# Performance work log

Measured on AMD Instinct MI355X. Metric: run time of the kernel, lower is better.

## Reference

```python
"""Hybrid decoder trunk: DEPTH post-norm (DeepNorm) layers, each a single mixer sub-layer made of
parallel head groups (Hymba-style) that all read the same residual stream x:
  A) forgetting attention (FoX): 8 heads x 128, softmax logits + cumulative log forget-gate bias
  B) short gated convolution (LFM2 style): B * causal_dwconv3(C * h)
  C) multi-scale causal pooling (PoolFormer style): 4 channel groups, trailing means over 2/4/8/16
     positions minus the token, per-group linear map, per-channel scale
Every branch is multiplied by a SiLU gate of its own width (Mamba-block widening); branch outputs
are concatenated over head groups and passed through one output projection.
  x <- LayerNorm(alpha * x + W_out concat[...])
Inputs : x (BATCH, SEQ, D_MODEL) float32 plus per-layer parameters stacked on a leading DEPTH axis.
Output : (BATCH, SEQ, D_MODEL).
"""
import jax, jax.numpy as jnp
from jax import lax

D_MODEL = 2048
BATCH = 8
SEQ = 4096
DEPTH = 4

MIX_W = D_MODEL
ATT_W = MIX_W // 2
HEAD_DIM = 128
N_ATT_HEADS = ATT_W // HEAD_DIM
CONV_W = MIX_W // 4
CONV_TAPS = 3
POOL_W = MIX_W - ATT_W - CONV_W
POOL_WINDOWS = (2, 4, 8, 16)
POOL_GROUP = POOL_W // len(POOL_WINDOWS)
Q_BLOCK = 128
LN_EPS = 1e-5
DEEPNORM_ALPHA = (2 * DEPTH) ** 0.25
DEEPNORM_BETA = (8 * DEPTH) ** -0.25

IN_WIDTHS = (ATT_W, ATT_W, ATT_W, ATT_W, N_ATT_HEADS,
             CONV_W, CONV_W, CONV_W, CONV_W, POOL_W, POOL_W)
IN_W = sum(IN_WIDTHS)
IN_SPLITS = tuple(sum(IN_WIDTHS[:i + 1]) for i in range(len(IN_WIDTHS) - 1))


def layer_norm(x, g, b):
    x32 = x.astype(jnp.float32)
    mu = jnp.mean(x32, axis=-1, keepdims=True)
    var = jnp.mean(jnp.square(x32 - mu), axis=-1, keepdims=True)
    return ((x32 - mu) * lax.rsqrt(var + LN_EPS) * g + b).astype(x.dtype)


def forgetting_attention(q, k, v, fg_logit, b_f):
    """q, k, v: (B, S, H, Dh); fg_logit: (B, S, H); b_f: (H,). Returns (B, S, H*Dh)."""
    b, s, h, dh = q.shape
    nb = s // Q_BLOCK
    log_f = jax.nn.log_sigmoid(fg_logit.astype(jnp.float32) + b_f.astype(jnp.float32))
    cum = jnp.cumsum(log_f, axis=1)
    cum_k = jnp.transpose(cum, (0, 2, 1))
    q_blocks = q.reshape(b, nb, Q_BLOCK, h, dh).transpose(1, 0, 2, 3, 4)
    c_blocks = cum.reshape(b, nb, Q_BLOCK, h).transpose(1, 0, 3, 2)
    k_pos = jnp.arange(s)
    scale = HEAD_DIM ** -0.5

    def block(args):
        qb, cb, i = args
        logits = jnp.einsum('bqhd,bkhd->bhqk', qb, k).astype(jnp.float32) * scale
        logits = logits + cb[..., None] - cum_k[:, :, None, :]
        q_pos = i * Q_BLOCK + jnp.arange(Q_BLOCK)
        causal = k_pos[None, :] <= q_pos[:, None]
        logits = jnp.where(causal, logits, -jnp.inf)
        p = jax.nn.softmax(logits, axis=-1).astype(v.dtype)
        return jnp.einsum('bhqk,bkhd->bqhd', p, v)

    out = lax.map(block, (q_blocks, c_blocks, jnp.arange(nb)))
    return out.transpose(1, 0, 2, 3, 4).reshape(b, s, h * dh)


def short_conv_mixer(gate_b, gate_c, h, conv_w):
    """B * causal_depthwise_conv3(C * h); all (B, S, CONV_W); conv_w: (CONV_TAPS, CONV_W)."""
    s = h.shape[1]
    u = gate_c * h
    up = jnp.pad(u, ((0, 0), (CONV_TAPS - 1, 0), (0, 0)))
    y = conv_w[0] * up[:, 0:s]
    for j in range(1, CONV_TAPS):
        y = y + conv_w[j] * up[:, j:j + s]
    return gate_b * y


def multiscale_pool_mixer(u, pool_w, pool_scale):
    """u: (B, S, POOL_W); pool_w: (G, PG, PG); pool_scale: (POOL_W,)."""
    s = u.shape[1]
    u32 = u.astype(jnp.float32)
    cs = jnp.pad(jnp.cumsum(u32, axis=1), ((0, 0), (1, 0), (0, 0)))
    t1 = jnp.arange(1, s + 1, dtype=jnp.float32)
    outs = []
    for g, w in enumerate(POOL_WINDOWS):
        sl = slice(g * POOL_GROUP, (g + 1) * POOL_GROUP)
        csg = cs[:, :, sl]
        lagged = jnp.pad(csg[:, :s - w + 1], ((0, 0), (w - 1, 0), (0, 0)))
        count = jnp.minimum(t1, float(w))
        mean = (csg[:, 1:] - lagged) / count[None, :, None]
        z = (mean - u32[:, :, sl]).astype(u.dtype)
        outs.append(jnp.einsum('bsc,cd->bsd', z, pool_w[g]))
    return jnp.concatenate(outs, axis=-1) * pool_scale


def setup_inputs(seed: int = 0) -> dict:
    key = jax.random.key(seed)
    ks = jax.random.split(key, 10)
    x = jax.random.normal(ks[0], (BATCH, SEQ, D_MODEL), jnp.float32)
    w_in = jax.random.normal(ks[1], (DEPTH, D_MODEL, IN_W), jnp.float32) * D_MODEL ** -0.5
    b_f = jax.random.uniform(ks[2], (DEPTH, N_ATT_HEADS), jnp.float32, 1.0, 4.0)
    conv_w = jax.random.normal(ks[3], (DEPTH, CONV_TAPS, CONV_W), jnp.float32) * CONV_TAPS ** -0.5
    pool_w = jax.random.normal(ks[4], (DEPTH, len(POOL_WINDOWS), POOL_GROUP, POOL_GROUP),
                               jnp.float32) * POOL_GROUP ** -0.5
    pool_scale = 1.0 + 0.1 * jax.random.normal(ks[5], (DEPTH, POOL_W), jnp.float32)
    w_out = jax.random.normal(ks[6], (DEPTH, MIX_W, D_MODEL), jnp.float32) * (
        MIX_W ** -0.5 * DEEPNORM_BETA)
    ln_g = 1.0 + 0.1 * jax.random.normal(ks[7], (DEPTH, D_MODEL), jnp.float32)
    ln_b = 0.02 * jax.random.normal(ks[8], (DEPTH, D_MODEL), jnp.float32)
    return {"x": x, "w_in": w_in, "b_f": b_f, "conv_w": conv_w, "pool_w": pool_w,
            "pool_scale": pool_scale, "w_out": w_out, "ln_g": ln_g, "ln_b": ln_b}


def reference(x, w_in, b_f, conv_w, pool_w, pool_scale, w_out, ln_g, ln_b):
    b, s, _ = x.shape
    for l in range(DEPTH):
        proj = jnp.einsum('bsd,de->bse', x, w_in[l])
        (q, k, v, g_att, fg, c_b, c_c, c_h, g_conv, p_u, g_pool) = jnp.split(
            proj, IN_SPLITS, axis=-1)
        heads = (b, s, N_ATT_HEADS, HEAD_DIM)
        y_att = forgetting_attention(q.reshape(heads), k.reshape(heads), v.reshape(heads),
                                     fg, b_f[l]) * jax.nn.silu(g_att)
        y_conv = short_conv_mixer(c_b, c_c, c_h, conv_w[l]) * jax.nn.silu(g_conv)
        y_pool = multiscale_pool_mixer(p_u, pool_w[l], pool_scale[l]) * jax.nn.silu(g_pool)
        y = jnp.concatenate([y_att, y_conv, y_pool], axis=-1)
        y = jnp.einsum('bse,ed->bsd', y, w_out[l])
        x = layer_norm(DEEPNORM_ALPHA * x + y, ln_g[l], ln_b[l])
    return x
```

## Files before the change

### kernel.hip

```cpp
#include <hip/hip_runtime.h>
#include <hip/hip_bf16.h>
#include <hip/hip_cooperative_groups.h>
#include <cstdio>
#include <cstdint>
namespace cg = cooperative_groups;

#ifndef MK_MULTI_LAUNCH
#define MK_MULTI_LAUNCH 0
#endif

namespace pg8 {
#define PG8_LAS __attribute__((address_space(3)))
typedef unsigned short bf16_t;
typedef short bf16x8 __attribute__((ext_vector_type(8)));
typedef float f32x4 __attribute__((ext_vector_type(4)));
typedef unsigned u32x4 __attribute__((ext_vector_type(4)));
constexpr int BM = 256, BK = 64, HALF = 128, HTB = HALF * BK * 2  , STAGE_BYTES = 8 * HTB, NXCD = 8, WGM = 8;

__host__ __device__ __forceinline__ int lds_byte(int r, int c) { const int st = (r >> 4) * 2 + (c >> 5), rr = r & 15, cc = c & 31, ob = rr * 64 + cc * 2; return st * 1024 + (ob ^ (((ob >> 9) & 1) << 5)); }
__host__ __device__ __forceinline__ void stage_rc(int b, int& R, int& C) { const int st = b / 1024, sb = b % 1024, swz = sb ^ (((sb >> 9) & 1) << 5); R = (st >> 1) * 16 + swz / 64; C = (st & 1) * 32 + (swz % 64) / 2; }
__host__ __device__ __forceinline__ int perm32(int rho) { const int n = rho >> 4, i = rho & 15; return 8 * (i >> 2) + 4 * n + (i & 3); }

struct Unit { int pm, pn; };
struct Gemm { const bf16_t* A; const bf16_t* Bt; int M, N, K; };
// ... 115 lines not shown
            PG8_WAIT_V(8); PG8_WAIT_L(0); PG8_BAR; PG8_MMA(1, 0, At, B0); PG8_MMA(1, 1, At, B1); PG8_BAR; PG8_SCHED;
            PG8_LDB(B0, 1, 0); PG8_LDB(B1, 1, 1); PG8_SCHED; PG8_LDA(At, 1, 0); PG8_STAGE(PG8_SA(0, 1), a2 + hstep, voffA);
            PG8_WAIT_V(8); PG8_WAIT_L(0); PG8_BAR; PG8_MMA(0, 0, At, B0); PG8_MMA(0, 1, At, B1); PG8_BAR; PG8_SCHED;
            PG8_LDA(At, 1, 1); PG8_STAGE(PG8_SB(1, 0), b3, voffB); PG8_STAGE(PG8_SB(1, 1), b3 + hstep, voffB); PG8_STAGE(PG8_SA(1, 0), a3, voffA);
            PG8_WAIT_V(8); PG8_WAIT_L(0); PG8_BAR; PG8_MMA(1, 0, At, B0); PG8_MMA(1, 1, At, B1); PG8_BAR; PG8_SCHED;
            } else {
            PG8_LDB(B0, 0, 0); PG8_SCHED; PG8_LDA(At, 0, 0); PG8_STAGE(PG8_SA(1, 1), a1 + hstep, voffA);
            PG8_WAIT_L(8); PG8_BAR; PG8_WAIT_L(0); PG8_MMA(0, 0, At, B0); PG8_BAR; PG8_SCHED;
            PG8_LDB(B1, 0, 1); PG8_STAGE(PG8_SB(0, 0), b2, voffB);
            PG8_BAR; PG8_WAIT_L(0); PG8_MMA(0, 1, At, B1); PG8_BAR;
            PG8_LDA(At, 0, 1); PG8_STAGE(PG8_SA(0, 0), a2, voffA);
            PG8_BAR; PG8_WAIT_L(0); PG8_MMA(1, 0, At, B0); PG8_BAR; PG8_SCHED;
            PG8_STAGE(PG8_SB(0, 1), b2 + hstep, voffB);
            PG8_WAIT_V(6); PG8_BAR; PG8_MMA(1, 1, At, B1); PG8_BAR;
            PG8_LDB(B0, 1, 0); PG8_SCHED; PG8_LDA(At, 1, 0); PG8_STAGE(PG8_SA(0, 1), a2 + hstep, voffA);
            PG8_WAIT_L(8); PG8_BAR; PG8_WAIT_L(0); PG8_MMA(0, 0, At, B0); PG8_BAR; PG8_SCHED;
            PG8_LDB(B1, 1, 1); PG8_STAGE(PG8_SB(1, 0), b3, voffB);
            PG8_BAR; PG8_WAIT_L(0); PG8_MMA(0, 1, At, B1); PG8_BAR;
            PG8_LDA(At, 1, 1); PG8_STAGE(PG8_SA(1, 0), a3, voffA);
            PG8_BAR; PG8_WAIT_L(0); PG8_MMA(1, 0, At, B0); PG8_BAR; PG8_SCHED;
            PG8_STAGE(PG8_SB(1, 1), b3 + hstep, voffB);
            PG8_WAIT_V(6); PG8_BAR; PG8_MMA(1, 1, At, B1); PG8_BAR;
            }
        }
        if constexpr (ALIGN_EPI) { if (wr == 0) PG8_BAR; }
        if constexpr (!Epi::AFTER_DRAIN) { E(acc, cur, wr, wc, fr, fq); S.done(cur); }
        if (!has_next) break;
#pragma unroll
        for (int a = 0; a < 2; ++a)
#pragma unroll
            for (int b = 0; b < 2; ++b)
#pragma unroll
                for (int m = 0; m < 4; ++m)
#pragma unroll
                    for (int n = 0; n < 2; ++n) acc[a][b][m][n] = (f32x4){0.f, 0.f, 0.f, 0.f};
        cur = nxt; cA = nA; cB = nB; ++ui;
        if constexpr (ALIGN_EPI) { if (wr == 1) PG8_BAR; }
    }
    PG8_WAIT_V(0);
    if constexpr (!ALIGN_EPI) { if (wr == 0) PG8_BAR; }
    PG8_BAR;
    if constexpr (Epi::AFTER_DRAIN) { E.fused(acc, cur, wr, wc, fr, fq, lds, wid, lane); S.done(cur); }
#undef PG8_SA
#undef PG8_SB
#undef PG8_STAGE
#undef PG8_LDA
#undef PG8_LDB
#undef PG8_MMA
#undef PG8_WAIT_V
#undef PG8_WAIT_L
#undef PG8_BAR
#undef PG8_SCHED
}
}

namespace att {
constexpr int D = 128, NW = 8, QBLK = 32, KVBLK = 64, QB = NW * QBLK;
constexpr int SHM_V = KVBLK * D * 2, SHM_K = KVBLK * D * 2;
constexpr int LDP = 7168, LDO = 2048;
constexpr float SCALE = 0.08838834764831845f; constexpr float THR = 8.f; constexpr bool WSKIP = false;
constexpr int KB_OFF = 2 * SHM_V + 2 * SHM_K + NW * 64 * 4;
constexpr int SCAN_OFF = KB_OFF + 4096 * 4;
constexpr int OST_OFF = SCAN_OFF + 64;
constexpr int ATT_LDS = OST_OFF + NW * QBLK * D * 2;
using bf16 = __hip_bfloat16;
typedef short bf16x8 __attribute__((ext_vector_type(8)));
typedef short s16x4 __attribute__((ext_vector_type(4)));
typedef float f32x16 __attribute__((ext_vector_type(16)));
typedef float f32x4 __attribute__((ext_vector_type(4)));
typedef unsigned u32x4 __attribute__((ext_vector_type(4)));
template <class A, class Bt> struct same_t { static constexpr bool v = false; };
template <class A> struct same_t<A, A> { static constexpr bool v = true; };
#define KSWZ(row, colB) ((row) * 256 + ((colB) ^ (((row) & 7) << 4)))
#define SBAR() __builtin_amdgcn_sched_barrier(0)
__device__ __forceinline__ int v_st(int k, int c) { const int kk = (k & ~0xC) | ((k & 4) << 1) | ((k & 8) >> 1); return ((kk >> 3) * 4 + (c >> 5)) * 512 + ((kk & 7) * 32 + (c & 31)) * 2; }
__device__ __forceinline__ int v_rd_base(int lane) { return ((lane & 3) << 3) | (((lane >> 2) & 3) << 6) | (((lane >> 4) & 1) << 5) | (((lane >> 5) & 1) << 8); }
constexpr int v_rd_off(int d0, int ks, int half) { return d0 * 512 + ks * 4096 + half * 2048; }
__device__ __forceinline__ int crow(int r, int hi) { return (r & 3) + 8 * (r >> 2) + 4 * hi; }
__device__ __forceinline__ unsigned cvtpk(float lo, float hi) {
    unsigned r; asm volatile("v_cvt_pk_bf16_f32 %0, %1, %2" : "=v"(r) : "v"(lo), "v"(hi)); return r;
}
__device__ __forceinline__ bf16x8 pack8(f32x4 a, f32x4 b) {
    u32x4 w = {cvtpk(a[0], a[1]), cvtpk(a[2], a[3]), cvtpk(b[0], b[1]), cvtpk(b[2], b[3])};
    return *reinterpret_cast<bf16x8*>(&w);
}
template <class T> __device__ __forceinline__ bf16x8 load8(const T* p) {
    if constexpr (same_t<T, float>::v) { return pack8(*(const f32x4*)p, *(const f32x4*)(p + 4)); }
    else { return *reinterpret_cast<const bf16x8*>(p); }
}
__device__ __forceinline__ void mask_tile(f32x16& p0, f32x16& p1, int dq, unsigned W) {
    const float NEG = -__builtin_inff();
#pragma unroll
    for (int r = 0; r < 16; ++r) {
        const int c = (r & 3) + 8 * (r >> 2);
        if ((unsigned)(dq - c) >= W) p0[r] = NEG;
        if ((unsigned)(dq - c - 32) >= W) p1[r] = NEG;
    }
}
__device__ __forceinline__ void partialSM(f32x16& p0, f32x16& p1, float& m_reg, float& mn, float& alpha) {
    float pmax = p0[0]; for (int r = 1; r < 16; ++r) pmax = fmaxf(pmax, p0[r]); for (int r = 0; r < 16; ++r) pmax = fmaxf(pmax, p1[r]);
    { auto rr = __builtin_amdgcn_permlane32_swap(__float_as_uint(pmax), __float_as_uint(pmax), false, false);
      pmax = fmaxf(__uint_as_float(rr[0]), __uint_as_float(rr[1])); }
    constexpr float C2 = 1.4426950408889634f * SCALE;
    if (__builtin_expect(__all((pmax - m_reg) * SCALE <= THR), 1)) { mn = m_reg; alpha = 1.f; }
    else { mn = fmaxf(m_reg, pmax); alpha = __builtin_amdgcn_exp2f((m_reg - mn) * C2); m_reg = mn; }
    const float mnL = -mn * C2;
    for (int r = 0; r < 16; ++r) p0[r] = fmaf(p0[r], C2, mnL); for (int r = 0; r < 16; ++r) p1[r] = fmaf(p1[r], C2, mnL);
    for (int r = 0; r < 16; ++r) p0[r] = __builtin_amdgcn_exp2f(p0[r]);
}
__device__ __forceinline__ void finishSM(f32x16& p0, f32x16& p1, float alpha, float& l_reg, bf16x8& pa0, bf16x8& pa1, bf16x8& pa2, bf16x8& pa3) {
    for (int r = 0; r < 16; ++r) p1[r] = __builtin_amdgcn_exp2f(p1[r]);
    float ps = 0; for (int r = 0; r < 16; ++r) ps += p0[r]; for (int r = 0; r < 16; ++r) ps += p1[r];
    { auto rr = __builtin_amdgcn_permlane32_swap(__float_as_uint(ps), __float_as_uint(ps), false, false);
      ps = __uint_as_float(rr[0]) + __uint_as_float(rr[1]); }
    l_reg = l_reg * alpha + ps;
#define PK4(P, B_, OUT) do { unsigned a0 = cvtpk(P[B_+0], P[B_+1]), a1 = cvtpk(P[B_+2], P[B_+3]);                          \
        unsigned b0 = cvtpk(P[B_+4], P[B_+5]), b1 = cvtpk(P[B_+6], P[B_+7]);                                             \
        auto r0 = __builtin_amdgcn_permlane32_swap(a0, b0, false, false); auto r1 = __builtin_amdgcn_permlane32_swap(a1, b1, false, false); \
        u32x4 w = {r0[0], r1[0], r0[1], r1[1]}; OUT = *reinterpret_cast<bf16x8*>(&w); } while (0)
    PK4(p0, 0, pa0); PK4(p0, 8, pa1); PK4(p1, 0, pa2); PK4(p1, 8, pa3);
#undef PK4
}
template <int KB, bool SK>
__device__ __forceinline__ void qkt(f32x16& p0, f32x16& p1, const char* K_lds, int r32, int hi, const bf16x8* qr, bool act) {
    if (SK && !act) { const float NEG = -__builtin_inff();
#pragma unroll
        for (int r = 0; r < 16; ++r) { p0[r] = NEG; p1[r] = NEG; } return; }
    p0 = f32x16{}; p1 = f32x16{};
    const char* kb[4];
#pragma unroll
    for (int dd = 0; dd < 4; ++dd) kb[dd] = K_lds + KB * SHM_K + KSWZ(r32, (dd * 16 + hi * 8) * 2);
#pragma unroll
    for (int d0 = 0; d0 < 8; ++d0) { const char* a = kb[d0 & 3] + (d0 >> 2) * 128;
        bf16x8 b0 = *reinterpret_cast<const bf16x8*>(a);
        bf16x8 b1 = *reinterpret_cast<const bf16x8*>(a + 32 * 256);
        p0 = __builtin_amdgcn_mfma_f32_32x32x16_bf16(b0, qr[d0], p0, 0, 0, 0);
        p1 = __builtin_amdgcn_mfma_f32_32x32x16_bf16(b1, qr[d0], p1, 0, 0, 0); }
}
template <int VB, bool SK>
__device__ __forceinline__ void pv_tile(f32x16* o, int vb0, bf16x8 pa0, bf16x8 pa1, bf16x8 pa2, bf16x8 pa3, bool act) {
    if (SK && !act) return;
#define TRRD(dst, off) asm volatile("ds_read_b64_tr_b16 %0, %1 offset:%2" : "=&v"(dst) : "v"(vb0), "i"(off) : "memory")
#define PV_D0(d0) do { s16x4 l0, l1, l2, l3, h0, h1, h2, h3; constexpr int b_ = VB * SHM_V + v_rd_off(d0, 0, 0);     \
        TRRD(l0, b_); TRRD(h0, b_ + 2048); TRRD(l1, b_ + 4096); TRRD(h1, b_ + 6144); TRRD(l2, b_ + 8192); TRRD(h2, b_ + 10240); TRRD(l3, b_ + 12288); TRRD(h3, b_ + 14336); \
        asm volatile("s_waitcnt lgkmcnt(0)" ::: "memory"); SBAR();                 \
        o[d0] = __builtin_amdgcn_mfma_f32_32x32x16_bf16(pa0, (bf16x8){l0[0], l0[1], l0[2], l0[3], h0[0], h0[1], h0[2], h0[3]}, o[d0], 0, 0, 0);   \
        o[d0] = __builtin_amdgcn_mfma_f32_32x32x16_bf16(pa1, (bf16x8){l1[0], l1[1], l1[2], l1[3], h1[0], h1[1], h1[2], h1[3]}, o[d0], 0, 0, 0);   \
        o[d0] = __builtin_amdgcn_mfma_f32_32x32x16_bf16(pa2, (bf16x8){l2[0], l2[1], l2[2], l2[3], h2[0], h2[1], h2[2], h2[3]}, o[d0], 0, 0, 0);   \
        o[d0] = __builtin_amdgcn_mfma_f32_32x32x16_bf16(pa3, (bf16x8){l3[0], l3[1], l3[2], l3[3], h3[0], h3[1], h3[2], h3[3]}, o[d0], 0, 0, 0); } while (0)
    PV_D0(0); PV_D0(1); PV_D0(2); PV_D0(3);
#undef PV_D0
#undef TRRD
}
template <class TIn>
__device__ __forceinline__ void fox_block(const TIn* Qp, const TIn* Kp, const TIn* Vp, const TIn* Gp, TIn* Op, int P0, char* lds) {
    int tid = threadIdx.x; asm volatile("" : "+v"(tid));
    const int wid = __builtin_amdgcn_readfirstlane(tid >> 6), lane = tid & 63, r32 = lane & 31, hi = lane >> 5;
    const int NT = (P0 + QB) / KVBLK;
    const int qlo = P0 + wid * QBLK, qm = qlo + r32 - 4 * hi;
    char* V_lds = lds; char* K_lds = lds + 2 * SHM_V;
    float* ws = (float*)(lds + 2 * SHM_V + 2 * SHM_K) + wid * 64; float* li_l = ws, * al_l = ws + 32;
    const float* kbl = (const float*)(lds + KB_OFF) + 4 * hi;
    const int sr = tid >> 4, sc = (tid & 15) * 8, vst0 = v_st(sr, sc), vst1 = v_st(32 + sr, sc), kws = KSWZ(sr, sc * 2);
    const unsigned vo0 = (unsigned)(sr * LDP + sc) * 2u, vo1 = vo0 + 32u * LDP * 2u;
    const int vb0 = (int)(uintptr_t)V_lds + v_rd_base(lane);
    bf16x8 qr[8];
    { const char* qb_ = (const char*)(Qp + (size_t)(wid * QBLK) * LDP) + (unsigned)(r32 * LDP + hi * 8) * 2u;
#pragma unroll
      for (int d0 = 0; d0 < 8; ++d0) qr[d0] = *(const bf16x8*)(qb_ + d0 * 32); }
    bf16x8 s0, s1;
#define LD2(p, t) do { const char* b_ = (const char*)((p) + (size_t)(t) * KVBLK * LDP); s0 = *(const bf16x8*)(b_ + vo0); s1 = *(const bf16x8*)(b_ + vo1); } while (0)
#define WRK(bf) do { *(bf16x8*)(K_lds + (bf) * SHM_K + kws) = s0; *(bf16x8*)(K_lds + (bf) * SHM_K + kws + 32 * 256) = s1; } while (0)
#define WRV(bf) do { *(bf16x8*)(V_lds + (bf) * SHM_V + vst0) = s0; *(bf16x8*)(V_lds + (bf) * SHM_V + vst1) = s1; } while (0)
#define KBASE(t) ((t) * KVBLK)
#define ADDB(P0_, P1_, t) do { const f32x4* kb4_ = (const f32x4*)(kbl + KBASE(t)); _Pragma("unroll") for (int g_ = 0; g_ < 4; ++g_) { const f32x4 a_ = kb4_[2 * g_], b_ = kb4_[8 + 2 * g_]; \
        _Pragma("unroll") for (int e_ = 0; e_ < 4; ++e_) { P0_[4 * g_ + e_] += a_[e_]; P1_[4 * g_ + e_] += b_[e_]; } } } while (0)
#define RESC(a) do { if (__any((a) < 1.f)) { if (hi == 0) al_l[r32] = (a); asm volatile("s_waitcnt lgkmcnt(0)" ::: "memory");              \
                     for (int d_ = 0; d_ < 4; ++d_) for (int r = 0; r < 16; ++r) o[d_][r] *= al_l[crow(r, hi)]; } } while (0)
    LD2(Kp, 0); WRK(0); LD2(Vp, 0); WRV(0);
    __syncthreads();
    float m_reg = -1e30f, l_reg = 0; f32x16 o[4] = {};
#define STEP(t, B_, NB_) do { const bool more_ = (t) + 1 < NT;                                                                \
        if (more_) LD2(Kp, (t) + 1);                                                                                          \
        f32x16 p0, p1; SBAR(); qkt<B_, false>(p0, p1, K_lds, r32, hi, qr, true); SBAR();                                      \
        if (more_) { WRK(NB_); LD2(Vp, (t) + 1); }                                                                            \
        ADDB(p0, p1, (t));                                                                                                    \
        if (KBASE(t) + KVBLK - 1 > qlo) mask_tile(p0, p1, qm - KBASE(t), 1u << 30);                                           \
        float mn_, al_; partialSM(p0, p1, m_reg, mn_, al_); RESC(al_);                                                        \
        bf16x8 pa0, pa1, pa2, pa3; finishSM(p0, p1, al_, l_reg, pa0, pa1, pa2, pa3); SBAR();                                  \
        pv_tile<B_, false>(o, vb0, pa0, pa1, pa2, pa3, true);                                                                 \
        if (more_) WRV(NB_);                                                                                                  \
        __syncthreads(); } while (0)
#pragma unroll 1
    for (int t = 0; t < NT; t += 2) { STEP(t, 0, 1); STEP(t + 1, 1, 0); }
    if (hi == 0) li_l[r32] = l_reg; asm volatile("s_waitcnt lgkmcnt(0)" ::: "memory");
    float rli[16];
#pragma unroll
    for (int r = 0; r < 16; ++r) rli[r] = __builtin_amdgcn_rcpf(li_l[crow(r, hi)]);
    {
        unsigned short* stg = (unsigned short*)(lds + OST_OFF) + wid * (QBLK * D);
#pragma unroll
        for (int r = 0; r < 16; ++r) { const int orow = crow(r, hi);
#pragma unroll
            for (int d0 = 0; d0 < 4; ++d0) { const float v = o[d0][r] * rli[r]; stg[orow * D + d0 * 32 + r32] = (unsigned short)(cvtpk(v, 0.f) & 0xffffu); } }
        asm volatile("s_waitcnt lgkmcnt(0)" ::: "memory");
        const unsigned go = (unsigned)((lane >> 4) * LDP + (lane & 15) * 8) * 2u, oo = (unsigned)((lane >> 4) * LDO + (lane & 15) * 8) * 2u, so = (unsigned)((lane >> 4) * D + (lane & 15) * 8);
#pragma unroll
        for (int i = 0; i < 8; ++i) {
            const u32x4 ov = *(const u32x4*)(stg + i * 4 * D + so);
            const u32x4 gv = *(const u32x4*)((const char*)(Gp + (size_t)(wid * QBLK + i * 4) * LDP) + go);
            u32x4 w;
#pragma unroll
            for (int e = 0; e < 4; ++e) w[e] = cvtpk(__uint_as_float(ov[e] << 16) * __uint_as_float(gv[e] << 16), __uint_as_float(ov[e] & 0xffff0000u) * __uint_as_float(gv[e] & 0xffff0000u));
            *(u32x4*)((char*)(Op + (size_t)(wid * QBLK + i * 4) * LDO) + oo) = w;
            if (i & 1) asm volatile("" ::: "memory"); }
    }
    __syncthreads();
#undef LD2
#undef WRK
#undef WRV
#undef KBASE
#undef ADDB
#undef RESC
#undef STEP
}
}

constexpr int DM = 2048, NBATCH = 8, SEQ = 4096, DEPTH = 4, MTOK = NBATCH * SEQ, NHEAD = 8;
constexpr int INW = 7176, PJ = 7168;
constexpr int C_Q = 0, C_K = 1024, C_V = 2048, C_GA = 3072, C_CB = 4096, C_CC = 4608, C_CH = 5120, C_GC = 5632, C_PU = 6144, C_GP = 6656;
constexpr int Y_ATT = 0, Y_CONV = 1024, Y_POOL = 1536;
constexpr float LN_EPS = 1e-5f;
constexpr float ALPHA = 1.6817928305074290f;
constexpr size_t MiB = 1u << 20;
constexpr size_t WS_WIN = 0, WS_WOUT = 112 * MiB, WS_WFG = 144 * MiB, WS_PWT = 145 * MiB, WS_LF = 146 * MiB, WS_XN = 148 * MiB, WS_PROJ = 276 * MiB, WS_Y = 724 * MiB, WS_END = 852 * MiB;
constexpr int LDS_BYTES = 155648;
static_assert(att::ATT_LDS <= LDS_BYTES, "LDS map");
constexpr int NWAVES = 8;

typedef unsigned short bf16u;
typedef float f32x4 __attribute__((ext_vector_type(4)));
typedef unsigned u32x4 __attribute__((ext_vector_type(4)));
typedef unsigned u32x2 __attribute__((ext_vector_type(2)));
typedef short bf16x8 __attribute__((ext_vector_type(8)));
#define LAS __attribute__((address_space(3)))
__device__ __forceinline__ unsigned pk2(float lo, float hi) { unsigned r; asm volatile("v_cvt_pk_bf16_f32 %0, %1, %2" : "=v"(r) : "v"(lo), "v"(hi)); return r; }
__device__ __forceinline__ float bflo(unsigned w) { return __uint_as_float(w << 16); }
__device__ __forceinline__ float bfhi(unsigned w) { return __uint_as_float(w & 0xffff0000u); }
__device__ __forceinline__ float wave_sum(float v) {
#pragma unroll
    for (int o = 1; o < 64; o <<= 1) v += __shfl_xor(v, o);
    return v;
}

struct Args { const float* x; const float* w_in; const float* b_f; const float* conv_w; const float* pool_w; const float* pool_scale; const float* w_out; const float* ln_g; const float* ln_b;
              float* out; unsigned char* ws; int ph_lo, ph_hi; };

__device__ __forceinline__ void transpose_item(const float* W, int ldw, int K, int src_n0, bf16u* WT, int dst_n0, int k0, LAS float* scr, int lane) {
#pragma unroll 8
    for (int i = 0; i < 32; ++i) { const int kk = 2 * i + (lane >> 5); scr[kk * 33 + (lane & 31)] = W[(size_t)(k0 + kk) * ldw + src_n0 + (lane & 31)]; }
    asm volatile("s_waitcnt lgkmcnt(0)" ::: "memory");
    const int c = lane & 7;
#pragma unroll
    for (int j = 0; j < 4; ++j) { const int n = (lane >> 3) + 8 * j; const LAS float* s = scr + (8 * c) * 33 + n;
        u32x4 o; o.x = pk2(s[0 * 33], s[1 * 33]); o.y = pk2(s[2 * 33], s[3 * 33]); o.z = pk2(s[4 * 33], s[5 * 33]); o.w = pk2(s[6 * 33], s[7 * 33]);
        *(u32x4*)(WT + (size_t)(dst_n0 + n) * K + k0 + 8 * c) = o; }
    asm volatile("s_waitcnt lgkmcnt(0)" ::: "memory");
}
__device__ __forceinline__ void prologue_phase(const Args& a, LAS unsigned char* lds, int gw, int NGW, int wave, int lane) {
    LAS float* scr = (LAS float*)(lds + wave * 16384);
    bf16u* WinT = (bf16u*)(a.ws + WS_WIN); bf16u* WoutT = (bf16u*)(a.ws + WS_WOUT); bf16u* Wfg = (bf16u*)(a.ws + WS_WFG); bf16u* PWt = (bf16u*)(a.ws + WS_PWT); bf16u* XN = (bf16u*)(a.ws + WS_XN);
    constexpr int I_IN = (DM / 64) * (PJ / 32), I_OUT = (DM / 64) * (DM / 32);
    for (int it = gw; it < DEPTH * (I_IN + I_OUT); it += NGW) {
        const int l = it / (I_IN + I_OUT); int r = it % (I_IN + I_OUT);
        if (r < I_IN) { const int nblk = PJ / 32, kb = r / nblk, nb = r % nblk, n0 = 32 * nb;
            transpose_item(a.w_in + (size_t)l * DM * INW, INW, DM, n0 + (n0 >= 4096 ? 8 : 0), WinT + (size_t)l * PJ * DM, n0, 64 * kb, scr, lane); }
        else { r -= I_IN; const int nblk = DM / 32, kb = r / nblk, nb = r % nblk;
            transpose_item(a.w_out + (size_t)l * DM * DM, DM, DM, 32 * nb, WoutT + (size_t)l * DM * DM, 32 * nb, 64 * kb, scr, lane); }
    }
    const int gt = gw * 64 + lane, NGT = NGW * 64;
    for (int e = gt; e < DEPTH * 8 * DM; e += NGT) { const int l = e / (8 * DM), n = (e / DM) & 7, k = e % DM;
        const float v = a.w_in[(size_t)l * DM * INW + (size_t)k * INW + 4096 + n]; Wfg[e] = (bf16u)(pk2(v, 0.f) & 0xffffu); }
    for (int e = gt; e < DEPTH * 4 * 128 * 128; e += NGT) { const int lg = e >> 14, d = (e >> 7) & 127, c = e & 127;
        const float v = a.pool_w[(size_t)lg * 16384 + c * 128 + d]; PWt[e] = (bf16u)(pk2(v, 0.f) & 0xffffu); }
    for (size_t e = (size_t)gt; e < (size_t)MTOK * DM / 8; e += NGT) { const f32x4 v0 = ((const f32x4*)a.x)[2 * e], v1 = ((const f32x4*)a.x)[2 * e + 1];
        u32x4 o; o.x = pk2(v0[0], v0[1]); o.y = pk2(v0[2], v0[3]); o.z = pk2(v1[0], v1[1]); o.w = pk2(v1[2], v1[3]); ((u32x4*)XN)[e] = o; }
}

__device__ __forceinline__ void fg_phase(const bf16u* XN, const bf16u* Wfg, const float* bf, float* LF, int gw, int NGW, int lane) {
    typedef float f4 __attribute__((ext_vector_type(4)));
    const int fr = lane & 15, fq = lane >> 4;
    for (int t = gw; t < MTOK / 16; t += NGW) {
        const bf16u* xr = XN + (size_t)(t * 16 + fr) * DM + fq * 32; const bf16u* wr_ = Wfg + (size_t)(fr & 7) * DM + fq * 32;
        f4 acc = {0.f, 0.f, 0.f, 0.f};
#pragma unroll 2
        for (int kc = 0; kc < DM; kc += 128) {
            bf16x8 xa[4], wb[4];
#pragma unroll
            for (int j = 0; j < 4; ++j) { xa[j] = *(const bf16x8*)(xr + kc + j * 8); wb[j] = *(const bf16x8*)(wr_ + kc + j * 8); }
#pragma unroll
            for (int j = 0; j < 4; ++j) acc = __builtin_amdgcn_mfma_f32_16x16x32_bf16(wb[j], xa[j], acc, 0, 0, 0);
        }
        if (fq < 2) { const int tok = t * 16 + fr, b = tok / SEQ, s = tok % SEQ;
#pragma unroll
            for (int e = 0; e < 4; ++e) { const int h = 4 * fq + e; const float z = acc[e] + bf[h];
                const float lf = fminf(z, 0.f) - log1pf(__expf(-fabsf(z)));
                LF[(size_t)(b * NHEAD + h) * SEQ + s] = lf; } }
    }
}

__device__ __forceinline__ void conv_phase(const bf16u* P, const float* cw, bf16u* Y, int gw, int NGW, int lane) {
    const int c0 = lane * 8;
    float w0[8], w1[8], w2[8];
#pragma unroll
    for (int j = 0; j < 8; ++j) { w0[j] = cw[c0 + j]; w1[j] = cw[512 + c0 + j]; w2[j] = cw[1024 + c0 + j]; }
    for (int t = gw; t < MTOK / 16; t += NGW) {
        const int tok0 = t * 16; const bool first = (tok0 % SEQ) == 0;
        float u1[8], u2[8];
#pragma unroll
        for (int j = 0; j < 8; ++j) { u1[j] = 0.f; u2[j] = 0.f; }
        if (!first) {
            const u32x4 c1 = *(const u32x4*)(P + (size_t)(tok0 - 1) * PJ + C_CC + c0), h1 = *(const u32x4*)(P + (size_t)(tok0 - 1) * PJ + C_CH + c0);
            const u32x4 c2 = *(const u32x4*)(P + (size_t)(tok0 - 2) * PJ + C_CC + c0), h2 = *(const u32x4*)(P + (size_t)(tok0 - 2) * PJ + C_CH + c0);
#pragma unroll
            for (int j = 0; j < 4; ++j) { u1[2 * j] = bflo(c1[j]) * bflo(h1[j]); u1[2 * j + 1] = bfhi(c1[j]) * bfhi(h1[j]); u2[2 * j] = bflo(c2[j]) * bflo(h2[j]); u2[2 * j + 1] = bfhi(c2[j]) * bfhi(h2[j]); }
        }
#pragma unroll 4
        for (int i = 0; i < 16; ++i) {
            const bf16u* row = P + (size_t)(tok0 + i) * PJ + c0;
            const u32x4 cc = *(const u32x4*)(row + C_CC), hh = *(const u32x4*)(row + C_CH), bb = *(const u32x4*)(row + C_CB), gg = *(const u32x4*)(row + C_GC);
            float u0[8], y[8];
#pragma unroll
            for (int j = 0; j < 4; ++j) { u0[2 * j] = bflo(cc[j]) * bflo(hh[j]); u0[2 * j + 1] = bfhi(cc[j]) * bfhi(hh[j]); }
#pragma unroll
            for (int j = 0; j < 4; ++j) {
                y[2 * j]     = bflo(bb[j]) * (w0[2 * j] * u2[2 * j] + w1[2 * j] * u1[2 * j] + w2[2 * j] * u0[2 * j]) * bflo(gg[j]);
                y[2 * j + 1] = bfhi(bb[j]) * (w0[2 * j + 1] * u2[2 * j + 1] + w1[2 * j + 1] * u1[2 * j + 1] + w2[2 * j + 1] * u0[2 * j + 1]) * bfhi(gg[j]); }
            u32x4 o; o.x = pk2(y[0], y[1]); o.y = pk2(y[2], y[3]); o.z = pk2(y[4], y[5]); o.w = pk2(y[6], y[7]);
            *(u32x4*)(Y + (size_t)(tok0 + i) * DM + Y_CONV + c0) = o;
#pragma unroll
            for (int j = 0; j < 8; ++j) { u2[j] = u1[j]; u1[j] = u0[j]; }
        }
    }
}

template <int G, int WIN>
__device__ __forceinline__ void pool_group(const bf16u* P, const bf16u* PWt, const float* ps, bf16u* Y, int tok0, int lane) {
    typedef float f4 __attribute__((ext_vector_type(4)));
    const int fr = lane & 15, fq = lane >> 4, tok = tok0 + fr, s = tok % SEQ;
    const int cnt = (s + 1 < WIN) ? s + 1 : WIN; const float rc = 1.0f / (float)cnt;
    f4 acc[8];
#pragma unroll
    for (int nb = 0; nb < 8; ++nb) acc[nb] = (f4){0.f, 0.f, 0.f, 0.f};
#pragma unroll 1
    for (int ks = 0; ks < 4; ++ks) {
        const bf16u* up = P + (size_t)tok * PJ + C_PU + G * 128 + ks * 32 + fq * 8;
        float sum[8], cur[8];
        { const u32x4 v = *(const u32x4*)up;
#pragma unroll
          for (int j = 0; j < 4; ++j) { cur[2 * j] = bflo(v[j]); cur[2 * j + 1] = bfhi(v[j]); sum[2 * j] = cur[2 * j]; sum[2 * j + 1] = cur[2 * j + 1]; } }
#pragma unroll
        for (int i = 1; i < WIN; ++i) { if (i < cnt) { const u32x4 v = *(const u32x4*)(up - (size_t)i * PJ);
#pragma unroll
            for (int j = 0; j < 4; ++j) { sum[2 * j] += bflo(v[j]); sum[2 * j + 1] += bfhi(v[j]); } }
            if ((i & 3) == 3) asm volatile("" ::: "memory"); }
        u32x4 zw;
        zw.x = pk2(sum[0] * rc - cur[0], sum[1] * rc - cur[1]); zw.y = pk2(sum[2] * rc - cur[2], sum[3] * rc - cur[3]);
        zw.z = pk2(sum[4] * rc - cur[4], sum[5] * rc - cur[5]); zw.w = pk2(sum[6] * rc - cur[6], sum[7] * rc - cur[7]);
        const bf16x8 zf = __builtin_bit_cast(bf16x8, zw);
#pragma unroll
        for (int nb = 0; nb < 8; ++nb) { const bf16x8 wf = *(const bf16x8*)(PWt + (size_t)(G * 128 + nb * 16 + fr) * 128 + ks * 32 + fq * 8);
            acc[nb] = __builtin_amdgcn_mfma_f32_16x16x32_bf16(wf, zf, acc[nb], 0, 0, 0); }
    }
#pragma unroll
    for (int nb = 0; nb < 8; ++nb) { const int col = G * 128 + nb * 16 + 4 * fq;
        const f32x4 sc = *(const f32x4*)(ps + col); const u32x2 gg = *(const u32x2*)(P + (size_t)tok * PJ + C_GP + col);
        u32x2 o; o.x = pk2(acc[nb][0] * sc[0] * bflo(gg.x), acc[nb][1] * sc[1] * bfhi(gg.x)); o.y = pk2(acc[nb][2] * sc[2] * bflo(gg.y), acc[nb][3] * sc[3] * bfhi(gg.y));
        *(u32x2*)(Y + (size_t)tok * DM + Y_POOL + col) = o; }
}
__device__ __forceinline__ void pool_phase(const bf16u* P, const bf16u* PWt, const float* ps, bf16u* Y, int gw, int NGW, int lane) {
    for (int t = gw; t < MTOK / 16; t += NGW) {
        pool_group<0, 2>(P, PWt, ps, Y, t * 16, lane); pool_group<1, 4>(P, PWt, ps, Y, t * 16, lane);
        pool_group<2, 8>(P, PWt, ps, Y, t * 16, lane); pool_group<3, 16>(P, PWt, ps, Y, t * 16, lane);
    }
}

__device__ __forceinline__ void ln_phase(float* X, const float* g, const float* bta, bf16u* XN, int gw, int NGW, int lane) {
    for (int m = gw; m < MTOK; m += NGW) {
        f32x4* xr = (f32x4*)(X + (size_t)m * DM) + lane;
        f32x4 v[8]; float s = 0.f;
#pragma unroll
        for (int j = 0; j < 8; ++j) { v[j] = xr[64 * j]; s += (v[j][0] + v[j][1]) + (v[j][2] + v[j][3]); }
        const float mean = wave_sum(s) * (1.f / DM); float s2 = 0.f;
#pragma unroll
        for (int j = 0; j < 8; ++j) { v[j] = v[j] - mean; s2 += (v[j][0] * v[j][0] + v[j][1] * v[j][1]) + (v[j][2] * v[j][2] + v[j][3] * v[j][3]); }
        const float rstd = 1.f / sqrtf(wave_sum(s2) * (1.f / DM) + LN_EPS);
        u32x2* o8 = (u32x2*)(XN + (size_t)m * DM) + lane;
#pragma unroll
        for (int j = 0; j < 8; ++j) { const f32x4 gg = ((const f32x4*)g)[64 * j + lane], bb = ((const f32x4*)bta)[64 * j + lane];
            const f32x4 o = v[j] * rstd * gg + bb; xr[64 * j] = o;
            u32x2 w; w.x = pk2(o[0], o[1]); w.y = pk2(o[2], o[3]); o8[64 * j] = w; }
    }
}

__device__ __forceinline__ void attn_phase(char* lds, const bf16u* P, bf16u* Y, const float* LF, int vcu) {
    using namespace att;
    int tid = threadIdx.x; asm volatile("" : "+v"(tid));
    const int lane = tid & 63, wid = tid >> 6;
    const int bh = vcu >> 2, s4 = vcu & 3, b = bh >> 3, h = bh & 7;
    {
        const float* lf = LF + (size_t)bh * SEQ + 8 * tid;
        const f32x4 a = *(const f32x4*)lf, c = *(const f32x4*)(lf + 4);
        float v0 = a[0], v1 = v0 + a[1], v2 = v1 + a[2], v3 = v2 + a[3], v4 = v3 + c[0], v5 = v4 + c[1], v6 = v5 + c[2], v7 = v6 + c[3];
        float incl = v7;
#pragma unroll
        for (int o = 1; o < 64; o <<= 1) { const float t = __shfl_up(incl, o); if (lane >= o) incl += t; }
        float* sc = (float*)(lds + SCAN_OFF);
        if (lane == 63) sc[wid] = incl;
        __syncthreads();
        float woff = 0.f;
#pragma unroll
        for (int w = 0; w < 8; ++w) if (w < wid) woff += sc[w];
        const float ex = woff + incl - v7; const float ns = -1.0f / SCALE;
        f32x4* kb = (f32x4*)(lds + KB_OFF) + 2 * tid;
        kb[0] = (f32x4){(ex + v0) * ns, (ex + v1) * ns, (ex + v2) * ns, (ex + v3) * ns};
        kb[1] = (f32x4){(ex + v4) * ns, (ex + v5) * ns, (ex + v6) * ns, (ex + v7) * ns};
        __syncthreads();
    }
    const bf16* Pb = (const bf16*)P + (size_t)b * SEQ * PJ + h * 128; bf16* Yb = (bf16*)Y + (size_t)b * SEQ * DM + Y_ATT + h * 128;
#pragma unroll 1
    for (int i = 0; i < 4; ++i) {
        const int qb = (i == 0 ? 15 - s4 : i == 1 ? 8 + s4 : i == 2 ? 7 - s4 : s4);
        fox_block<bf16>(Pb + (size_t)qb * QB * PJ + C_Q, Pb + C_K, Pb + C_V, Pb + (size_t)qb * QB * PJ + C_GA, Yb + (size_t)qb * QB * DM, qb * QB, lds);
    }
}

__global__ void __launch_bounds__(NWAVES * 64, 2) hybrid_fwd(Args a) {
    extern __shared__ __attribute__((aligned(16))) unsigned char lds[];
    const int tid = threadIdx.x, lane = tid & 63, wave = __builtin_amdgcn_readfirstlane(tid >> 6);
    const int G = gridDim.x, bx = blockIdx.x; const int vcu = (G % 8 == 0) ? (bx % 8) * (G / 8) + bx / 8 : bx;
    const int gw = vcu * NWAVES + wave, NGW = G * NWAVES;
    bf16u* WinT = (bf16u*)(a.ws + WS_WIN); bf16u* WoutT = (bf16u*)(a.ws + WS_WOUT); bf16u* Wfg = (bf16u*)(a.ws + WS_WFG); bf16u* PWt = (bf16u*)(a.ws + WS_PWT);
    float* LF = (float*)(a.ws + WS_LF); bf16u* XN = (bf16u*)(a.ws + WS_XN); bf16u* PROJ = (bf16u*)(a.ws + WS_PROJ); bf16u* Y = (bf16u*)(a.ws + WS_Y);
    const int lo = a.ph_lo, hi = a.ph_hi;
#define IN(k) (lo <= (k) && (k) < hi)
#if MK_MULTI_LAUNCH
#define SEAM(k) do { } while (0)
#else
#define SEAM(k) do { if (IN(k) && IN((k) + 1)) { __syncthreads(); cg::this_grid().sync(); } } while (0)
#endif
#define OPQ() int ln_ = lane, gw_ = gw; asm volatile("" : "+v"(ln_)); asm volatile("" : "+s"(gw_))
    if (IN(0)) { OPQ(); prologue_phase(a, (LAS unsigned char*)lds, gw_, NGW, wave, ln_); }
    SEAM(0);
#pragma unroll 1
    for (int l = 0; l < DEPTH; ++l) {
        const int p = 1 + 4 * l;
        if (IN(p)) {
            pg8::Gemm g{XN, WinT + (size_t)l * PJ * DM, MTOK, PJ, DM}; pg8::StaticOrder S; S.init(MTOK, PJ, G, bx);
            pg8::EpiProj E{PROJ, PJ};
            pg8::gemm_phase<pg8::EpiProj, pg8::StaticOrder, true, true>((LAS unsigned char*)lds, g, S, E);
            { OPQ(); fg_phase(XN, Wfg + (size_t)l * 8 * DM, a.b_f + l * NHEAD, LF, gw_, NGW, ln_); }
        }
        SEAM(p);
        if (IN(p + 1)) {
            for (int v = vcu; v < 256; v += G) attn_phase((char*)lds, PROJ, Y, LF, v);
            { OPQ(); conv_phase(PROJ, a.conv_w + (size_t)l * 3 * 512, Y, gw_, NGW, ln_); }
            { OPQ(); pool_phase(PROJ, PWt + (size_t)l * 4 * 16384, a.pool_scale + (size_t)l * 512, Y, gw_, NGW, ln_); }
        }
        SEAM(p + 1);
        if (IN(p + 2)) {
            pg8::Gemm g{Y, WoutT + (size_t)l * DM * DM, MTOK, DM, DM}; pg8::StaticOrder S; S.init(MTOK, DM, G, bx);
            pg8::EpiRes E{l == 0 ? a.x : a.out, a.out, DM, ALPHA};
            pg8::gemm_phase<pg8::EpiRes, pg8::StaticOrder, true, true>((LAS unsigned char*)lds, g, S, E);
        }
        SEAM(p + 2);
        if (IN(p + 3)) { OPQ(); ln_phase(a.out, a.ln_g + (size_t)l * DM, a.ln_b + (size_t)l * DM, XN, gw_, NGW, ln_); }
        SEAM(p + 3);
    }
#undef IN
#undef SEAM
}

extern "C" void kernel_launch(void* const* d_in, const int* in_sizes, int n_in, void* d_out, int out_size, void* d_ws, size_t ws_size, hipStream_t stream) {
    static int grid = 0;
    if (grid == 0) {
        if (n_in != 9 || in_sizes[0] != MTOK * DM || out_size != MTOK * DM || ws_size < WS_END) { fprintf(stderr, "kernel_launch: unexpected shapes (n_in %d, in0 %d, out %d, ws %zu)\n", n_in, n_in > 0 ? in_sizes[0] : -1, out_size, ws_size); grid = -1; return; }
        int dev = 0, cus = 0, per_cu = 0;
        (void)hipGetDevice(&dev); (void)hipDeviceGetAttribute(&cus, hipDeviceAttributeMultiprocessorCount, dev);
        if (hipFuncSetAttribute((const void*)hybrid_fwd, hipFuncAttributeMaxDynamicSharedMemorySize, LDS_BYTES) != hipSuccess) { fprintf(stderr, "kernel_launch: hipFuncSetAttribute failed\n"); grid = -1; return; }
        (void)hipOccupancyMaxActiveBlocksPerMultiprocessor(&per_cu, (const void*)hybrid_fwd, NWAVES * 64, LDS_BYTES);
        (void)hipGetLastError();
        if (per_cu < 1) per_cu = 1;
        grid = cus > 0 ? cus : 256;
    }
    if (grid < 0) return;
    Args a{};
    a.x = (const float*)d_in[0]; a.w_in = (const float*)d_in[1]; a.b_f = (const float*)d_in[2]; a.conv_w = (const float*)d_in[3]; a.pool_w = (const float*)d_in[4];
    a.pool_scale = (const float*)d_in[5]; a.w_out = (const float*)d_in[6]; a.ln_g = (const float*)d_in[7]; a.ln_b = (const float*)d_in[8];
    a.out = (float*)d_out; a.ws = (unsigned char*)d_ws;
    constexpr int NPH = 1 + 4 * DEPTH;
#if MK_MULTI_LAUNCH
    for (int ph = 0; ph < NPH; ++ph) { a.ph_lo = ph; a.ph_hi = ph + 1; hipLaunchKernelGGL(hybrid_fwd, dim3(grid), dim3(NWAVES * 64), LDS_BYTES, stream, a); }
#else
    a.ph_lo = 0; a.ph_hi = NPH;
    void* args[] = {&a};
    hipError_t e = hipLaunchCooperativeKernel((const void*)hybrid_fwd, dim3(grid), dim3(NWAVES * 64), args, LDS_BYTES, stream);
    if (e != hipSuccess) fprintf(stderr, "cooperative launch failed: %s (grid %d)\n", hipGetErrorString(e), grid);
#endif
}
```

Before: 7.888 ms.

## Software-pipeline FoX attention loop and prefetch next query block across seams

```diff
diff --git a/kernel.hip b/kernel.hip
--- a/kernel.hip
+++ b/kernel.hip
@@ -291,78 +291,143 @@
 #undef PV_D0
 #undef TRRD
 }
-template <class TIn>
-__device__ __forceinline__ void fox_block(const TIn* Qp, const TIn* Kp, const TIn* Vp, const TIn* Gp, TIn* Op, int P0, char* lds) {
+template <class TIn, class TOut> struct BlockRef { const TIn* Q; const TIn* K; const TIn* V; const TIn* G; TOut* O; int P0; };
+template <class TIn> struct Seam {
+    bf16x8 qr[8];
+    bf16x8 st_k0, st_k1;
+};
+__device__ __forceinline__ int swa_jlo(int P0, int W) { const int lowk = P0 - W + 1; return lowk > 0 ? lowk / KVBLK : 0; }
+#define ROW(p, k0, rr) ((const TIn*)((const char*)((p) + (size_t)(k0) * LDP) + ((rr) == sr ? vo0 : vo1)))
+#define VMW() asm volatile("s_waitcnt vmcnt(0)" ::: "memory")
+#define VMWN(n) asm volatile("s_waitcnt vmcnt(%0)" :: "i"(n) : "memory")
+#define SLOAD_H(Kp, Vp, k0) do { } while (0)
+#define SWRITE_HK(bf) do { *(bf16x8*)(K_lds + (bf) * SHM_K + kws) = S.st_k0; *(bf16x8*)(K_lds + (bf) * SHM_K + kws + 32 * 256) = S.st_k1; } while (0)
+#define SWRITE_HV(bf) do { } while (0)
+#define SWRITE_H(bf) do { SWRITE_HV(bf); SWRITE_HK(bf); } while (0)
+#define SLOAD_F(p, k0) do { S.st_k0 = load8<TIn>(ROW(p, k0, sr)); S.st_k1 = load8<TIn>(ROW(p, k0, 32 + sr)); } while (0)
+#define SWRITE_KF(bf) do { *(bf16x8*)(K_lds + (bf) * SHM_K + kws) = S.st_k0; *(bf16x8*)(K_lds + (bf) * SHM_K + kws + 32 * 256) = S.st_k1; } while (0)
+#define SWRITE_VF(bf) do { *(bf16x8*)(V_lds + (bf) * SHM_V + vst0) = S.st_k0; *(bf16x8*)(V_lds + (bf) * SHM_V + vst1) = S.st_k1; } while (0)
+template <class TIn, class TOut>
+__device__ __forceinline__ void causal_swa_prime(const BlockRef<TIn, TOut>& cur, int W, char* lds, Seam<TIn>& S) {
+    constexpr bool F32 = true;
     int tid = threadIdx.x; asm volatile("" : "+v"(tid));
     const int wid = __builtin_amdgcn_readfirstlane(tid >> 6), lane = tid & 63, r32 = lane & 31, hi = lane >> 5;
-    const int NT = (P0 + QB) / KVBLK;
-    const int qlo = P0 + wid * QBLK, qm = qlo + r32 - 4 * hi;
+    const int sr = tid >> 4, sc = (tid & 15) * 8, kws = KSWZ(sr, sc * 2); char* K_lds = lds + 2 * SHM_V;
+    const unsigned vo0 = (unsigned)(sr * LDP + sc) * 2u, vo1 = vo0 + 32u * LDP * 2u;
+    const int kb0 = ((cur.P0 + QB) / KVBLK - 1) * KVBLK;
+    { const unsigned qo = (unsigned)(r32 * LDP + hi * 8) * 2u; const char* qb_ = (const char*)(cur.Q + (size_t)(wid * QBLK) * LDP);
+      for (int d0 = 0; d0 < 8; ++d0) S.qr[d0] = load8<TIn>((const TIn*)(qb_ + qo) + d0 * 16); }
+    if constexpr (F32) { SLOAD_F(cur.K, kb0); VMW(); SWRITE_KF(0); SBAR(); SLOAD_F(cur.V, kb0); }
+    else { SLOAD_H(cur.K, cur.V, kb0); VMW(); SWRITE_HK(0); }
+    __syncthreads();
+}
+template <class TIn, class TOut>
+__device__ __forceinline__ void causal_swa_block(const BlockRef<TIn, TOut>& cur, const BlockRef<TIn, TOut>& nxt, int skv, int W, char* lds, Seam<TIn>& S) {
+    constexpr bool F32 = true;
+    int tid = threadIdx.x; asm volatile("" : "+v"(tid));
+    const int wid = __builtin_amdgcn_readfirstlane(tid >> 6), lane = tid & 63, r32 = lane & 31, hi = lane >> 5;
+    const int j_lo = swa_jlo(cur.P0, W);
+    int j_hi = (cur.P0 + QB - 1) / KVBLK + 1; if (j_hi > skv / KVBLK) j_hi = skv / KVBLK;
+    const int NT = j_hi - j_lo;
+    const int kbn = ((nxt.P0 + QB) / KVBLK - 1) * KVBLK;
+    const int qlo = cur.P0 + wid * QBLK, qm = qlo + r32 - 4 * hi;
     char* V_lds = lds; char* K_lds = lds + 2 * SHM_V;
     float* ws = (float*)(lds + 2 * SHM_V + 2 * SHM_K) + wid * 64; float* li_l = ws, * al_l = ws + 32;
     const float* kbl = (const float*)(lds + KB_OFF) + 4 * hi;
+    float m_reg = -1e30f, l_reg = 0; f32x16 o[4] = {};
+    const unsigned vo0 = (unsigned)((tid >> 4) * LDP + (tid & 15) * 8) * 2u, vo1 = vo0 + 32u * LDP * 2u;
     const int sr = tid >> 4, sc = (tid & 15) * 8, vst0 = v_st(sr, sc), vst1 = v_st(32 + sr, sc), kws = KSWZ(sr, sc * 2);
-    const unsigned vo0 = (unsigned)(sr * LDP + sc) * 2u, vo1 = vo0 + 32u * LDP * 2u;
     const int vb0 = (int)(uintptr_t)V_lds + v_rd_base(lane);
-    bf16x8 qr[8];
-    { const char* qb_ = (const char*)(Qp + (size_t)(wid * QBLK) * LDP) + (unsigned)(r32 * LDP + hi * 8) * 2u;
-#pragma unroll
-      for (int d0 = 0; d0 < 8; ++d0) qr[d0] = *(const bf16x8*)(qb_ + d0 * 32); }
-    bf16x8 s0, s1;
-#define LD2(p, t) do { const char* b_ = (const char*)((p) + (size_t)(t) * KVBLK * LDP); s0 = *(const bf16x8*)(b_ + vo0); s1 = *(const bf16x8*)(b_ + vo1); } while (0)
-#define WRK(bf) do { *(bf16x8*)(K_lds + (bf) * SHM_K + kws) = s0; *(bf16x8*)(K_lds + (bf) * SHM_K + kws + 32 * 256) = s1; } while (0)
-#define WRV(bf) do { *(bf16x8*)(V_lds + (bf) * SHM_V + vst0) = s0; *(bf16x8*)(V_lds + (bf) * SHM_V + vst1) = s1; } while (0)
-#define KBASE(t) ((t) * KVBLK)
+    const TIn* Kh = cur.K; const TIn* Vh = cur.V;
+#define RESC(a) do { if (__any((a) < 1.f)) { if (hi == 0) al_l[r32] = (a); asm volatile("s_waitcnt lgkmcnt(0)" ::: "memory");              \
+                     for (int d_ = 0; d_ < 4; ++d_) for (int r = 0; r < 16; ++r) o[d_][r] *= al_l[crow(r, hi)]; } } while (0)
+#define KBASE(t) ((j_hi - 1 - (t)) * KVBLK)
+#define ACT(t) (KBASE(t) <= qlo + QBLK - 1 && KBASE(t) + KVBLK - 1 >= qlo - W + 1)
+#define MASKT(P0_, P1_, t) do { const int kb_ = KBASE(t); if ((!SK || ACT(t)) && (kb_ + KVBLK - 1 > qlo || kb_ <= qlo + QBLK - 1 - W)) mask_tile(P0_, P1_, qm - kb_, (unsigned)W); } while (0)
 #define ADDB(P0_, P1_, t) do { const f32x4* kb4_ = (const f32x4*)(kbl + KBASE(t)); _Pragma("unroll") for (int g_ = 0; g_ < 4; ++g_) { const f32x4 a_ = kb4_[2 * g_], b_ = kb4_[8 + 2 * g_]; \
         _Pragma("unroll") for (int e_ = 0; e_ < 4; ++e_) { P0_[4 * g_ + e_] += a_[e_]; P1_[4 * g_ + e_] += b_[e_]; } } } while (0)
-#define RESC(a) do { if (__any((a) < 1.f)) { if (hi == 0) al_l[r32] = (a); asm volatile("s_waitcnt lgkmcnt(0)" ::: "memory");              \
-                     for (int d_ = 0; d_ < 4; ++d_) for (int r = 0; r < 16; ++r) o[d_][r] *= al_l[crow(r, hi)]; } } while (0)
-    LD2(Kp, 0); WRK(0); LD2(Vp, 0); WRV(0);
+    constexpr int NQL = 8;
+    constexpr bool SK = WSKIP && !F32;
+#define SEAM_K0() do { VMWN(NQL); if constexpr (F32) { SWRITE_KF(0); SBAR(); SLOAD_F(nxt.V, kbn); } else { SWRITE_HK(0); } SBAR(); } while (0)
+    f32x16 pA0, pA1, pB0, pB1; float mnA, mnB, alA, alB; bf16x8 pa0, pa1, pa2, pa3;
+    if constexpr (F32) { VMW(); SWRITE_VF(0); SBAR(); } else { SWRITE_HV(0); SBAR(); }
+    if (NT > 1) { if constexpr (F32) SLOAD_F(Kh, KBASE(1)); else SLOAD_H(Kh, Vh, KBASE(1)); }
+    SBAR(); qkt<0, SK>(pA0, pA1, K_lds, r32, hi, S.qr, ACT(0));
+    if constexpr (F32) { if (NT > 1) { VMW(); SWRITE_KF(1); SBAR(); SLOAD_F(Vh, KBASE(1)); } }
+    ADDB(pA0, pA1, 0); MASKT(pA0, pA1, 0); partialSM(pA0, pA1, m_reg, mnA, alA);
+    if (NT > 1) { VMW(); if constexpr (F32) { SWRITE_VF(1); SBAR(); if (NT > 2) SLOAD_F(Kh, KBASE(2)); } else SWRITE_H(1); }
     __syncthreads();
-    float m_reg = -1e30f, l_reg = 0; f32x16 o[4] = {};
-#define STEP(t, B_, NB_) do { const bool more_ = (t) + 1 < NT;                                                                \
-        if (more_) LD2(Kp, (t) + 1);                                                                                          \
-        f32x16 p0, p1; SBAR(); qkt<B_, false>(p0, p1, K_lds, r32, hi, qr, true); SBAR();                                      \
-        if (more_) { WRK(NB_); LD2(Vp, (t) + 1); }                                                                            \
-        ADDB(p0, p1, (t));                                                                                                    \
-        if (KBASE(t) + KVBLK - 1 > qlo) mask_tile(p0, p1, qm - KBASE(t), 1u << 30);                                           \
-        float mn_, al_; partialSM(p0, p1, m_reg, mn_, al_); RESC(al_);                                                        \
-        bf16x8 pa0, pa1, pa2, pa3; finishSM(p0, p1, al_, l_reg, pa0, pa1, pa2, pa3); SBAR();                                  \
-        pv_tile<B_, false>(o, vb0, pa0, pa1, pa2, pa3, true);                                                                 \
-        if (more_) WRV(NB_);                                                                                                  \
-        __syncthreads(); } while (0)
-#pragma unroll 1
-    for (int t = 0; t < NT; t += 2) { STEP(t, 0, 1); STEP(t + 1, 1, 0); }
+#define HALF_STEP(PX0, PX1, mnX, alX, PY0, PY1, alY, t, KB, VB, SB) do {                                                      \
+        SBAR(); qkt<KB, SK>(PX0, PX1, K_lds, r32, hi, S.qr, ACT(t));                                             \
+        finishSM(PY0, PY1, alY, l_reg, pa0, pa1, pa2, pa3); SBAR();                                                           \
+        if ((t) + 1 < NT) { if constexpr (F32) { VMW(); SWRITE_KF(SB); SBAR(); SLOAD_F(Vh, KBASE((t) + 1)); }  \
+                            else { SLOAD_H(Kh, Vh, KBASE((t) + 1)); } SBAR(); }                                               \
+        pv_tile<VB, SK>(o, vb0, pa0, pa1, pa2, pa3, ACT((t) - 1)); ADDB(PX0, PX1, (t)); MASKT(PX0, PX1, (t)); partialSM(PX0, PX1, m_reg, mnX, alX);                                        \
+        __syncthreads();                                                                                                      \
+        if ((t) + 1 < NT) { VMW(); if constexpr (F32) { SWRITE_VF(SB); SBAR(); if ((t) + 2 < NT) SLOAD_F(Kh, KBASE((t) + 2)); } \
+                            else { SWRITE_H(SB); } }                                                                          \
+        RESC(alX); __syncthreads(); } while (0)
+    for (int t = 1; t + 1 < NT; t += 2) {
+        HALF_STEP(pB0, pB1, mnB, alB, pA0, pA1, alA, t, 1, 0, 0);
+        HALF_STEP(pA0, pA1, mnA, alA, pB0, pB1, alB, t + 1, 0, 1, 1);
+    }
+    const bool even = (NT & 1) == 0;
+    if (even) { SBAR(); qkt<1, SK>(pB0, pB1, K_lds, r32, hi, S.qr, ACT(NT - 1)); SBAR(); }
+#define QROW(e) (nxt.Q + (size_t)(wid * QBLK + r32) * LDP + ((e) >> 1) * 16 + hi * 8 + ((e) & 1) * 4)
+    { SLOAD_F(nxt.K, kbn); SBAR();
+#pragma unroll
+        for (int d0 = 0; d0 < 8; ++d0) S.qr[d0] = load8<TIn>((const TIn*)((const char*)(nxt.Q + (size_t)(wid * QBLK) * LDP) + (unsigned)(r32 * LDP + hi * 8) * 2u) + d0 * 16); }
+    SBAR();
+    finishSM(pA0, pA1, alA, l_reg, pa0, pa1, pa2, pa3); SBAR();
+#undef QROW
+    pv_tile<0, SK>(o, vb0, pa0, pa1, pa2, pa3, ACT(even ? NT - 2 : NT - 1));
+    if (even) { ADDB(pB0, pB1, NT - 1); MASKT(pB0, pB1, NT - 1); partialSM(pB0, pB1, m_reg, mnB, alB); __syncthreads(); RESC(alB);
+        finishSM(pB0, pB1, alB, l_reg, pa0, pa1, pa2, pa3); SBAR(); pv_tile<1, SK>(o, vb0, pa0, pa1, pa2, pa3, ACT(NT - 1)); }
+    SBAR(); SEAM_K0();
     if (hi == 0) li_l[r32] = l_reg; asm volatile("s_waitcnt lgkmcnt(0)" ::: "memory");
     float rli[16];
 #pragma unroll
     for (int r = 0; r < 16; ++r) rli[r] = __builtin_amdgcn_rcpf(li_l[crow(r, hi)]);
     {
+        unsigned le = (unsigned)lane; asm volatile("" : "+v"(le));
+        const unsigned r32e = le & 31u, hie = le >> 5;
         unsigned short* stg = (unsigned short*)(lds + OST_OFF) + wid * (QBLK * D);
 #pragma unroll
         for (int r = 0; r < 16; ++r) { const int orow = crow(r, hi);
 #pragma unroll
-            for (int d0 = 0; d0 < 4; ++d0) { const float v = o[d0][r] * rli[r]; stg[orow * D + d0 * 32 + r32] = (unsigned short)(cvtpk(v, 0.f) & 0xffffu); } }
+            for (int d0 = 0; d0 < 4; ++d0) { const float v = o[d0][r] * rli[r]; stg[(((r & 3) + 8 * (r >> 2)) * D + d0 * 32) + (4 * D * hie + r32e)] = (unsigned short)(cvtpk(v, 0.f) & 0xffffu); } }
         asm volatile("s_waitcnt lgkmcnt(0)" ::: "memory");
-        const unsigned go = (unsigned)((lane >> 4) * LDP + (lane & 15) * 8) * 2u, oo = (unsigned)((lane >> 4) * LDO + (lane & 15) * 8) * 2u, so = (unsigned)((lane >> 4) * D + (lane & 15) * 8);
+        const unsigned go = ((le >> 4) * LDP + (le & 15u) * 8u) * 2u, oo = ((le >> 4) * LDO + (le & 15u) * 8u) * 2u, so = (le >> 4) * D + (le & 15u) * 8u;
 #pragma unroll
         for (int i = 0; i < 8; ++i) {
             const u32x4 ov = *(const u32x4*)(stg + i * 4 * D + so);
-            const u32x4 gv = *(const u32x4*)((const char*)(Gp + (size_t)(wid * QBLK + i * 4) * LDP) + go);
+            const u32x4 gv = *(const u32x4*)((const char*)(cur.G + (size_t)(wid * QBLK + i * 4) * LDP) + go);
             u32x4 w;
 #pragma unroll
             for (int e = 0; e < 4; ++e) w[e] = cvtpk(__uint_as_float(ov[e] << 16) * __uint_as_float(gv[e] << 16), __uint_as_float(ov[e] & 0xffff0000u) * __uint_as_float(gv[e] & 0xffff0000u));
-            *(u32x4*)((char*)(Op + (size_t)(wid * QBLK + i * 4) * LDO) + oo) = w;
+            *(u32x4*)((char*)(cur.O + (size_t)(wid * QBLK + i * 4) * LDO) + oo) = w;
             if (i & 1) asm volatile("" ::: "memory"); }
     }
     __syncthreads();
-#undef LD2
-#undef WRK
-#undef WRV
+#undef RESC
 #undef KBASE
+#undef ACT
+#undef MASKT
 #undef ADDB
-#undef RESC
-#undef STEP
-}
+#undef SEAM_K0
+#undef HALF_STEP
+}
+#undef ROW
+#undef VMW
+#undef VMWN
+#undef SLOAD_H
+#undef SWRITE_HK
+#undef SWRITE_HV
+#undef SWRITE_H
+#undef SLOAD_F
+#undef SWRITE_KF
+#undef SWRITE_VF
+
 }
 
 constexpr int DM = 2048, NBATCH = 8, SEQ = 4096, DEPTH = 4, MTOK = NBATCH * SEQ, NHEAD = 8;
@@ -567,11 +632,20 @@
         __syncthreads();
     }
     const bf16* Pb = (const bf16*)P + (size_t)b * SEQ * PJ + h * 128; bf16* Yb = (bf16*)Y + (size_t)b * SEQ * DM + Y_ATT + h * 128;
+    const int W = 1 << 30;
+#define QBOF(i) ((i) == 0 ? 15 - s4 : (i) == 1 ? 8 + s4 : (i) == 2 ? 7 - s4 : s4)
+#define MKREF(r, qb) do { (r).Q = Pb + (size_t)(qb) * QB * PJ + C_Q; (r).K = Pb + C_K; (r).V = Pb + C_V; (r).G = Pb + (size_t)(qb) * QB * PJ + C_GA; (r).O = Yb + (size_t)(qb) * QB * DM; (r).P0 = (qb) * QB; } while (0)
+    BlockRef<bf16, bf16> cur, nxt; MKREF(cur, QBOF(0));
+    Seam<bf16> S;
+    causal_swa_prime<bf16, bf16>(cur, W, lds, S);
 #pragma unroll 1
     for (int i = 0; i < 4; ++i) {
-        const int qb = (i == 0 ? 15 - s4 : i == 1 ? 8 + s4 : i == 2 ? 7 - s4 : s4);
-        fox_block<bf16>(Pb + (size_t)qb * QB * PJ + C_Q, Pb + C_K, Pb + C_V, Pb + (size_t)qb * QB * PJ + C_GA, Yb + (size_t)qb * QB * DM, qb * QB, lds);
-    }
+        if (i < 3) { const int qn = QBOF(i + 1); MKREF(nxt, qn); } else nxt = cur;
+        causal_swa_block<bf16, bf16>(cur, nxt, SEQ, W, lds, S);
+        cur = nxt;
+    }
+#undef QBOF
+#undef MKREF
 }
 
 __global__ void __launch_bounds__(NWAVES * 64, 2) hybrid_fwd(Args a) {
```

New measurement: 7.668 ms. -2.8%, faster.
